# Performance work log

Hardware: AMD Instinct MI355X
Metric: run time of the kernel (lower is better)

Reference implementation:

```python
import jax
import jax.numpy as jnp
from jax import lax
import numpy as np

D_MODEL = 1024
BATCH = 16
SEQ = 256
DEPTH = 2
DEC_BATCH = 2
DEC_SEQ = 4096
PAST_LEN = 512

GRID_W = 64
Q_BLOCK = 128
ROPE_THETA = 10000.0
EPS = 1e-6

GQA_HEADS = 8
GQA_KV_HEADS = 2
GQA_REP = GQA_HEADS // GQA_KV_HEADS
GQA_HEAD_DIM = 64
GQA_WIDTH = GQA_HEADS * GQA_HEAD_DIM
GQA_KV_WIDTH = GQA_KV_HEADS * GQA_HEAD_DIM
GLA_HEADS = 4
GLA_DK = 64
GLA_DV = 128
GLA_WIDTH = GLA_HEADS * GLA_DV
GLA_K_WIDTH = GLA_HEADS * GLA_DK
GLA_RANK = 16
GLA_NORMALIZER = 16.0
GLA_CHUNK = 64
MLA_HEADS = 4
MLA_Q_LORA = 256
MLA_KV_LORA = 256
MLA_NOPE_DIM = 64
MLA_ROPE_DIM = 32
MLA_V_DIM = 128
MLA_WIDTH = MLA_HEADS * MLA_V_DIM

IN_SPLITS = (GQA_WIDTH, GQA_KV_WIDTH, GQA_KV_WIDTH, GQA_WIDTH,
             GLA_K_WIDTH, GLA_K_WIDTH, GLA_WIDTH, GLA_WIDTH, GLA_RANK, GLA_RANK,
             MLA_Q_LORA, MLA_KV_LORA, MLA_ROPE_DIM, MLA_WIDTH,
             D_MODEL, D_MODEL, D_MODEL)
N_IN = sum(IN_SPLITS)


def rms_norm(x, g):
    xf = x.astype(jnp.float32)
    y = xf * lax.rsqrt(jnp.mean(xf * xf, axis=-1, keepdims=True) + EPS)
    return (y * g.astype(jnp.float32)).astype(x.dtype)


def rope_1d(x, pos):
    half = x.shape[-1] // 2
    freqs = ROPE_THETA ** (-jnp.arange(half, dtype=jnp.float32) / half)
    ang = pos[:, None] * freqs
    ang = ang.reshape((1, ang.shape[0]) + (1,) * (x.ndim - 3) + (half,))
    cos, sin = jnp.cos(ang), jnp.sin(ang)
    xf = x.astype(jnp.float32)
    x1, x2 = xf[..., :half], xf[..., half:]
    return jnp.concatenate([x1 * cos - x2 * sin, x1 * sin + x2 * cos], axis=-1).astype(x.dtype)


def axial_rope(x, row, col):
    h = x.shape[-1] // 2
    return jnp.concatenate([rope_1d(x[..., :h], row), rope_1d(x[..., h:], col)], axis=-1)


def block_attention(q, k, v):
    b, nq, g, r, dq = q.shape
    dv = v.shape[-1]
    scale = dq ** -0.5
    qb = q.reshape(b, nq // Q_BLOCK, Q_BLOCK, g, r, dq).swapaxes(0, 1)

    def one_block(qi):
        s = jnp.einsum('bqgrd,bkgd->bgrqk', qi, k).astype(jnp.float32) * scale
        p = jax.nn.softmax(s, axis=-1).astype(v.dtype)
        return jnp.einsum('bgrqk,bkgv->bqgrv', p, v)

    o = lax.map(one_block, qb)
    return o.swapaxes(0, 1).reshape(b, nq, g * r, dv)


def gla_chunked(q, k, v, log_a, s0):
    b, n, h, dk = q.shape
    dv = v.shape[-1]
    nc = n // GLA_CHUNK

    def chunks(t):
        return t.astype(jnp.float32).reshape((b, nc, GLA_CHUNK) + t.shape[2:]).swapaxes(0, 1)

    mask = jnp.tril(jnp.ones((GLA_CHUNK, GLA_CHUNK), dtype=bool))[None, :, :, None, None]

    def step(s, inp):
        qc, kc, vc, gc = inp
        cum = jnp.cumsum(gc, axis=1)
        last = cum[:, -1]
        o_inter = jnp.einsum('bchk,bhkv->bchv', qc * jnp.exp(cum), s)
        decay = jnp.exp(jnp.where(mask, cum[:, :, None] - cum[:, None, :], -jnp.inf))
        att = jnp.einsum('bihk,bjhk,bijhk->bhij', qc, kc, decay)
        o_intra = jnp.einsum('bhij,bjhv->bihv', att, vc)
        s_new = jnp.exp(last)[..., None] * s + jnp.einsum(
            'bjhk,bjhv->bhkv', kc * jnp.exp(last[:, None] - cum), vc)
        return s_new, o_inter + o_intra

    s_fin, o = lax.scan(step, s0.astype(jnp.float32), (chunks(q), chunks(k), chunks(v), chunks(log_a)))
    return o.swapaxes(0, 1).reshape(b, n, h, dv), s_fin


def gla_bidirectional(q, k, v, la_f, la_b, s0_f, s0_b):
    flip = lambda t: jnp.flip(t, axis=1)
    o_f, s_f = gla_chunked(q, k, v, la_f, s0_f)
    o_b, s_b = gla_chunked(flip(q), flip(k), flip(v), flip(la_b), s0_b)
    return o_f + flip(o_b), s_f, s_b


def modulation(cond, w, b):
    m = (jax.nn.silu(cond) @ w + b)[..., None, :]
    return jnp.split(m, 3, axis=-1)


def mixer(h, p, pos, cache):
    bsz, n, _ = h.shape
    z = h @ p['w_in']
    offs = [int(i) for i in np.cumsum(IN_SPLITS)[:-1]]
    (qa, ka, va, ga, qg, kg, vg, gg, rf, rb,
     qlat, kvlat, kr, gc, m1, m2, m3) = jnp.split(z, offs, axis=-1)
    is_ctx = cache is None

    qa = rms_norm(qa.reshape(bsz, n, GQA_KV_HEADS, GQA_REP, GQA_HEAD_DIM), p['g_q_norm'])
    ka = rms_norm(ka.reshape(bsz, n, GQA_KV_HEADS, GQA_HEAD_DIM), p['g_k_norm'])
    va = va.reshape(bsz, n, GQA_KV_HEADS, GQA_HEAD_DIM)
    if is_ctx:
        k_all, v_all = ka, va
    else:
        row, col = pos
        qa = axial_rope(qa, row, col)
        k_all = jnp.concatenate([cache['gqa_k'].astype(h.dtype), axial_rope(ka, row, col)], axis=1)
        v_all = jnp.concatenate([cache['gqa_v'].astype(h.dtype), va], axis=1)
    y_a = block_attention(qa, k_all, v_all).reshape(bsz, n, GQA_WIDTH)
    y_a = (y_a * jax.nn.silu(ga)) @ p['w_o_gqa']

    qg = qg.reshape(bsz, n, GLA_HEADS, GLA_DK) * (GLA_DK ** -0.5)
    kg = kg.reshape(bsz, n, GLA_HEADS, GLA_DK)
    vg = vg.reshape(bsz, n, GLA_HEADS, GLA_DV)
    la_f = jax.nn.log_sigmoid((rf @ p['w_gla_decay_fwd'] + p['b_gla_decay_fwd']).astype(jnp.float32))
    la_b = jax.nn.log_sigmoid((rb @ p['w_gla_decay_bwd'] + p['b_gla_decay_bwd']).astype(jnp.float32))
    la_f = la_f.reshape(bsz, n, GLA_HEADS, GLA_DK) / GLA_NORMALIZER
    la_b = la_b.reshape(bsz, n, GLA_HEADS, GLA_DK) / GLA_NORMALIZER
    if is_ctx:
        s0_f = jnp.zeros((bsz, GLA_HEADS, GLA_DK, GLA_DV), jnp.float32)
        s0_b = s0_f
    else:
        s0_f, s0_b = cache['gla_fwd'], cache['gla_bwd']
    o_g, s_f, s_b = gla_bidirectional(qg, kg, vg, la_f, la_b, s0_f, s0_b)
    o_g = rms_norm(o_g.astype(h.dtype), p['g_gla_out']).reshape(bsz, n, GLA_WIDTH)
    y_b = (o_g * jax.nn.silu(gg)) @ p['w_o_gla']

    cq = (rms_norm(qlat, p['g_mla_q']) @ p['w_mla_uq']).reshape(bsz, n, MLA_HEADS, MLA_NOPE_DIM + MLA_ROPE_DIM)
    q_nope, q_rope = cq[..., :MLA_NOPE_DIM], cq[..., MLA_NOPE_DIM:]
    ckv = rms_norm(kvlat, p['g_mla_kv'])
    if is_ctx:
        ckv_all, kr_all = ckv, kr
    else:
        q_rope = axial_rope(q_rope, row, col)
        kr_lat = axial_rope(kr[:, :, None, :], row, col)[:, :, 0]
        ckv_all = jnp.concatenate([cache['mla_ckv'].astype(h.dtype), ckv], axis=1)
        kr_all = jnp.concatenate([cache['mla_krope'].astype(h.dtype), kr_lat], axis=1)
    nk = ckv_all.shape[1]
    kv = (ckv_all @ p['w_mla_ukv']).reshape(bsz, nk, MLA_HEADS, MLA_NOPE_DIM + MLA_V_DIM)
    k_nope, v_c = kv[..., :MLA_NOPE_DIM], kv[..., MLA_NOPE_DIM:]
    k_c = jnp.concatenate(
        [k_nope, jnp.broadcast_to(kr_all[:, :, None, :], (bsz, nk, MLA_HEADS, MLA_ROPE_DIM))], axis=-1)
    q_c = jnp.concatenate([q_nope, q_rope], axis=-1)[:, :, :, None, :]
    y_c = block_attention(q_c, k_c, v_c).reshape(bsz, n, MLA_WIDTH)
    y_c = (y_c * jax.nn.silu(gc)) @ p['w_o_mla']

    merged = jax.nn.sigmoid(m1) * y_a + jax.nn.sigmoid(m2) * y_b + jax.nn.sigmoid(m3) * y_c
    out = merged @ p['w_out']
    ctx_tensors = (ka, va, ckv, kr, s_f, s_b) if is_ctx else None
    return out, ctx_tensors


def setup_inputs(seed: int = 0) -> dict:
    key = jax.random.key(seed)
    keys = iter(jax.random.split(key, 40))
    L, D = DEPTH, D_MODEL

    def nrm(shape, scale):
        return jax.random.normal(next(keys), shape, jnp.float32) * scale

    return {
        'x_prompt': nrm((BATCH, SEQ, D), 1.0),
        'x_sample': nrm((DEC_BATCH, DEC_SEQ, D), 1.0),
        'cache_gqa_k': nrm((DEC_BATCH, DEPTH, PAST_LEN, GQA_KV_HEADS, GQA_HEAD_DIM), 1.0),
        'cache_gqa_v': nrm((DEC_BATCH, DEPTH, PAST_LEN, GQA_KV_HEADS, GQA_HEAD_DIM), 1.0),
        'cache_mla_ckv': nrm((DEC_BATCH, DEPTH, PAST_LEN, MLA_KV_LORA), 1.0),
        'cache_mla_krope': nrm((DEC_BATCH, DEPTH, PAST_LEN, MLA_ROPE_DIM), 1.0),
        'state_gla_fwd': nrm((DEC_BATCH, DEPTH, GLA_HEADS, GLA_DK, GLA_DV), 0.5),
        'state_gla_bwd': nrm((DEC_BATCH, DEPTH, GLA_HEADS, GLA_DK, GLA_DV), 0.5),
        'c': nrm((DEC_BATCH, D), 1.0),
        'c_ctx': nrm((D,), 1.0),
        'w_mod': nrm((L, D, 3 * D), 0.5 * D ** -0.5),
        'b_mod': nrm((L, 3 * D), 0.02),
        'g_pre': 1.0 + nrm((L, D), 0.02),
        'g_post': 1.0 + nrm((L, D), 0.02),
        'w_in': nrm((L, D, N_IN), D ** -0.5),
        'g_q_norm': 1.0 + nrm((L, GQA_HEAD_DIM), 0.02),
        'g_k_norm': 1.0 + nrm((L, GQA_HEAD_DIM), 0.02),
        'w_gla_decay_fwd': nrm((L, GLA_RANK, GLA_K_WIDTH), GLA_RANK ** -0.5),
        'b_gla_decay_fwd': nrm((L, GLA_K_WIDTH), 0.1),
        'w_gla_decay_bwd': nrm((L, GLA_RANK, GLA_K_WIDTH), GLA_RANK ** -0.5),
        'b_gla_decay_bwd': nrm((L, GLA_K_WIDTH), 0.1),
        'g_gla_out': 1.0 + nrm((L, GLA_DV), 0.02),
        'g_mla_q': 1.0 + nrm((L, MLA_Q_LORA), 0.02),
        'g_mla_kv': 1.0 + nrm((L, MLA_KV_LORA), 0.02),
        'w_mla_uq': nrm((L, MLA_Q_LORA, MLA_HEADS * (MLA_NOPE_DIM + MLA_ROPE_DIM)), MLA_Q_LORA ** -0.5),
        'w_mla_ukv': nrm((L, MLA_KV_LORA, MLA_HEADS * (MLA_NOPE_DIM + MLA_V_DIM)), MLA_KV_LORA ** -0.5),
        'w_o_gqa': nrm((L, GQA_WIDTH, D), GQA_WIDTH ** -0.5),
        'w_o_gla': nrm((L, GLA_WIDTH, D), GLA_WIDTH ** -0.5),
        'w_o_mla': nrm((L, MLA_WIDTH, D), MLA_WIDTH ** -0.5),
        'w_out': nrm((L, D, D), D ** -0.5),
    }

# ... rest of the reference not shown
```

## Files before the change

kernel.hip:

```cpp
#include <hip/hip_runtime.h>
#include <hip/hip_cooperative_groups.h>
#include <cstdio>
namespace cg = cooperative_groups;

typedef unsigned short bfr;
typedef __attribute__((ext_vector_type(8))) short bf16x8;
typedef __attribute__((ext_vector_type(4))) float f32x4;
typedef __attribute__((ext_vector_type(4))) unsigned u32x4;
typedef __attribute__((ext_vector_type(2))) unsigned u32x2;

#define NROWS 12288
#define NCTX 4096
#define ZLD 6976
#define LDT 72
#define SMEM_SHORTS (4 * 128 * LDT)

#define C_QA 0
#define C_KA 512
#define C_VA 640
#define C_GA 768
#define C_QG 1280
#define C_KG 1536
#define C_VG 1792
#define C_GG 2304
// ... 256 lines not shown
      asm volatile("s_waitcnt vmcnt(0)" ::: "memory");
    }
    __builtin_amdgcn_s_barrier();
    if (kt + 3 < nk) issue(kt + 3);
    const bfr* Ps = sm + (kt & 3) * STG;
    const bfr* Qs = Ps + 4096;
    bf16x8 pf[4], qf[NQ];
#pragma unroll
    for (int m = 0; m < 4; m++) pf[m] = *(const bf16x8*)(Ps + (wr * 64 + m * 16 + l15) * 32 + pos);
#pragma unroll
    for (int n = 0; n < NQ; n++) qf[n] = *(const bf16x8*)(Qs + (wc * 16 * NQ + n * 16 + l15) * 32 + pos);
#pragma unroll
    for (int m = 0; m < 4; m++)
#pragma unroll
      for (int n = 0; n < NQ; n++) acc[m][n] = mfma16(pf[m], qf[n], acc[m][n]);
  }
  __syncthreads();
}

template <int NQ>
__device__ __forceinline__ void gemm256x128(const bfr* __restrict__ P, long ldp, int pmax,
                                            const bfr* __restrict__ Q, long ldq, int K,
                                            f32x4 (&acc)[8][NQ], bfr* sm) {
  constexpr int QI = NQ / 2;
  constexpr int STG = 8192 + QI * 2048;
  const int tid = TIDX, lane = tid & 63, wid = tid >> 6;
  const int wr = wid >> 1, wc = wid & 1;
  const int l15 = lane & 15, g = lane >> 4;
  const bfr* pp[4];
  const bfr* qp[QI];
  {
    const int r0 = tid >> 2;
    const int c = (tid & 3) ^ (((tid >> 5) & 1) * 3);
#pragma unroll
    for (int i = 0; i < 4; i++) pp[i] = P + (long)min(r0 + 64 * i, pmax - 1) * ldp + c * 8;
#pragma unroll
    for (int i = 0; i < QI; i++) qp[i] = Q + (long)(r0 + 64 * i) * ldq + c * 8;
  }
  const int nk = K >> 5;
  auto issue = [&](int T, int stg) {
    bfr* nb_ = sm + stg * STG;
    glds16(pp[0] + T * 32, nb_ + tid * 8);
    glds16(pp[1] + T * 32, nb_ + 2048 + tid * 8);
    glds16(pp[2] + T * 32, nb_ + 4096 + tid * 8);
    glds16(pp[3] + T * 32, nb_ + 6144 + tid * 8);
#pragma unroll
    for (int i = 0; i < QI; i++) glds16(qp[i] + T * 32, nb_ + 8192 + i * 2048 + tid * 8);
  };
  issue(0, 0);
  issue(1, 1);
  const int pos = (g ^ (((l15 >> 3) & 1) * 3)) * 8;
  int st = 0;
  for (int kt = 0; kt < nk; kt++) {
    if (kt + 1 < nk) {
      if (QI == 2) asm volatile("s_waitcnt vmcnt(6)" ::: "memory"); else asm volatile("s_waitcnt vmcnt(5)" ::: "memory");
    } else {
      asm volatile("s_waitcnt vmcnt(0)" ::: "memory");
    }
    __builtin_amdgcn_s_barrier();
    if (kt + 2 < nk) issue(kt + 2, st == 0 ? 2 : st - 1);
    const bfr* Ps = sm + st * STG;
    const bfr* Qs = Ps + 8192;
    st = (st == 2) ? 0 : st + 1;
    bf16x8 qf[NQ], pf[8];
#pragma unroll
    for (int n = 0; n < NQ; n++) qf[n] = *(const bf16x8*)(Qs + (wc * 16 * NQ + n * 16 + l15) * 32 + pos);
#pragma unroll
    for (int m = 0; m < 8; m++) pf[m] = *(const bf16x8*)(Ps + (wr * 128 + m * 16 + l15) * 32 + pos);
#pragma unroll
    for (int m = 0; m < 8; m++)
#pragma unroll
      for (int n = 0; n < NQ; n++) acc[m][n] = mfma16(pf[m], qf[n], acc[m][n]);
    __builtin_amdgcn_sched_group_barrier(0x100, NQ + 2, 0);
#pragma unroll
    for (int i = 0; i < 6; i++) {
      __builtin_amdgcn_sched_group_barrier(0x008, NQ, 0);
      __builtin_amdgcn_sched_group_barrier(0x100, 1, 0);
    }
    __builtin_amdgcn_sched_group_barrier(0x008, 2 * NQ, 0);
  }
  __syncthreads();
}

template <int NQ, bool PIPE>
__device__ __forceinline__ void gemm128k64(const bfr* __restrict__ P, long ldp, int pmax,
                                           const bfr* __restrict__ Q, long ldq, int K,
                                           f32x4 (&acc)[4][NQ], bfr* sm) {
  constexpr int STG = 8192 + 2048 * NQ;
  const int tid = TIDX, lane = tid & 63, wid = tid >> 6;
  const int wr = wid >> 1, wc = wid & 1;
  const int l15 = lane & 15, g = lane >> 4;
  const bfr* pp[4];
  const bfr* qp[NQ];
  {
    const int r0 = tid >> 3;
    const int c = (tid & 7) ^ ((tid >> 4) & 7);
#pragma unroll
    for (int i = 0; i < 4; i++) pp[i] = P + (long)min(r0 + 32 * i, pmax - 1) * ldp + c * 8;
#pragma unroll
    for (int i = 0; i < NQ; i++) qp[i] = Q + (long)(r0 + 32 * i) * ldq + c * 8;
  }
  const int nk = K >> 6;
#pragma unroll
  for (int i = 0; i < 4; i++) glds16(pp[i], sm + i * 2048 + tid * 8);
#pragma unroll
  for (int i = 0; i < NQ; i++) glds16(qp[i], sm + 8192 + i * 2048 + tid * 8);
  const int swz = l15 >> 1;
  for (int kt = 0; kt < nk; kt++) {
    asm volatile("s_waitcnt vmcnt(0)" ::: "memory");
    __builtin_amdgcn_s_barrier();
    if (kt + 1 < nk) {
      bfr* nb = sm + ((kt + 1) & 1) * STG;
#pragma unroll
      for (int i = 0; i < 4; i++) glds16(pp[i] + (kt + 1) * 64, nb + i * 2048 + tid * 8);
#pragma unroll
      for (int i = 0; i < NQ; i++) glds16(qp[i] + (kt + 1) * 64, nb + 8192 + i * 2048 + tid * 8);
    }
    const bfr* Ps = sm + (kt & 1) * STG;
    const bfr* Qs = Ps + 8192;
    if (PIPE) {
      bf16x8 pf[2][4], qf[2][NQ];
#pragma unroll
      for (int kk = 0; kk < 2; kk++) {
        const int pos = ((kk * 4 + g) ^ swz) * 8;
#pragma unroll
        for (int m = 0; m < 4; m++) pf[kk][m] = *(const bf16x8*)(Ps + (wr * 64 + m * 16 + l15) * 64 + pos);
#pragma unroll
        for (int n = 0; n < NQ; n++) qf[kk][n] = *(const bf16x8*)(Qs + (wc * 16 * NQ + n * 16 + l15) * 64 + pos);
      }
#pragma unroll
      for (int kk = 0; kk < 2; kk++)
#pragma unroll
        for (int m = 0; m < 4; m++)
#pragma unroll
          for (int n = 0; n < NQ; n++) acc[m][n] = mfma16(pf[kk][m], qf[kk][n], acc[m][n]);
      __builtin_amdgcn_sched_group_barrier(0x100, 4 + NQ, 0);
#pragma unroll
      for (int i = 0; i < 4 + NQ; i++) {
        __builtin_amdgcn_sched_group_barrier(0x008, NQ == 4 ? 2 : 1, 0);
        __builtin_amdgcn_sched_group_barrier(0x100, 1, 0);
      }
      __builtin_amdgcn_sched_group_barrier(0x008, NQ == 4 ? 16 : 10, 0);
    } else {
#pragma unroll
      for (int kk = 0; kk < 2; kk++) {
        bf16x8 pf[4], qf[NQ];
        const int pos = ((kk * 4 + g) ^ swz) * 8;
#pragma unroll
        for (int m = 0; m < 4; m++) pf[m] = *(const bf16x8*)(Ps + (wr * 64 + m * 16 + l15) * 64 + pos);
#pragma unroll
        for (int n = 0; n < NQ; n++) qf[n] = *(const bf16x8*)(Qs + (wc * 16 * NQ + n * 16 + l15) * 64 + pos);
#pragma unroll
        for (int m = 0; m < 4; m++)
#pragma unroll
          for (int n = 0; n < NQ; n++) acc[m][n] = mfma16(pf[m], qf[n], acc[m][n]);
      }
    }
  }
  __syncthreads();
}

__device__ __forceinline__ void phase_s0(const Params& p, bfr* sm) {
  const int tid = TIDX;
  float* rope = (float*)(p.ws + WS_ROPE);
  for (int idx = blockIdx.x * 256 + tid; idx < 1536; idx += gridDim.x * 256) {
    if (idx < 1024) {
      int pos = idx >> 4, i = idx & 15;
      float fr = powf(10000.f, -(float)i / 16.f);
      float a = (float)pos * fr;
      rope[idx] = cosf(a);
      rope[1024 + idx] = sinf(a);
    } else {
      int j = idx - 1024;
      int pos = j >> 3, i = j & 7;
      float fr = powf(10000.f, -(float)i / 8.f);
      float a = (float)pos * fr;
      rope[2048 + j] = cosf(a);
      rope[2560 + j] = sinf(a);
    }
  }
  float* smf = (float*)sm;
  float* modp = (float*)(p.ws + WS_MODP);
  for (int it = blockIdx.x; it < 768; it += gridDim.x) {
    int l = it / 384, rem = it % 384, cgp = rem >> 3, ks = rem & 7;
    int col = cgp * 64 + (tid & 63), kq = tid >> 6;
    const float* w = p.in[10] + (long)l * 1024 * 3072 + col;
    float a0 = 0.f, a1 = 0.f, a2 = 0.f;
    int k0 = ks * 128 + kq * 32;
#pragma unroll 8
    for (int k = k0; k < k0 + 32; k++) {
      float wv = w[(long)k * 3072];
      a0 += siluf(p.in[9][k]) * wv;
      a1 += siluf(p.in[8][k]) * wv;
      a2 += siluf(p.in[8][1024 + k]) * wv;
    }
    smf[(kq * 3 + 0) * 64 + (tid & 63)] = a0;
    smf[(kq * 3 + 1) * 64 + (tid & 63)] = a1;
    smf[(kq * 3 + 2) * 64 + (tid & 63)] = a2;
    __syncthreads();
    if (tid < 192) {
      int c = tid >> 6, cc = tid & 63;
      float s = smf[(0 * 3 + c) * 64 + cc] + smf[(1 * 3 + c) * 64 + cc] + smf[(2 * 3 + c) * 64 + cc] + smf[(3 * 3 + c) * 64 + cc];
      modp[((ks * 2 + l) * 3 + c) * 3072 + cgp * 64 + cc] = s;
    }
    __syncthreads();
  }
}

__device__ __forceinline__ void phase_s1(const Params& p) {
  float* modp = (float*)(p.ws + WS_MODP);
  float* mod = (float*)(p.ws + WS_MOD);
  for (int idx = blockIdx.x * 256 + TIDX; idx < 2 * 3 * 3072; idx += gridDim.x * 256) {
    int l = idx / 9216, n = idx % 3072;
    float s = p.in[11][l * 3072 + n];
#pragma unroll
    for (int ks = 0; ks < 8; ks++) s += modp[ks * 18432 + idx];
    mod[idx] = s;
  }
}

__device__ __forceinline__ void wconv_tile(const float* __restrict__ src, int K, int N, bfr* __restrict__ dst,
                                           int tk, int tn, float* smf) {
  bfr* sT = (bfr*)smf;
  const int tid = TIDX;
  const int n4 = (tid & 15) * 4, kb = tid >> 4;
#pragma unroll
  for (int i = 0; i < 4; i++) {
    int k = kb + 16 * i;
    float4 v = *(const float4*)(src + (long)(tk * 64 + k) * N + tn * 64 + n4);
    sT[(n4 + 0) * 72 + k] = f2bf(v.x);
    sT[(n4 + 1) * 72 + k] = f2bf(v.y);
    sT[(n4 + 2) * 72 + k] = f2bf(v.z);
    sT[(n4 + 3) * 72 + k] = f2bf(v.w);
  }
  __syncthreads();
#pragma unroll
  for (int i = 0; i < 2; i++) {
    int c = tid + 256 * i;
    int n = c >> 3, kc = c & 7;
    *(u32x4*)(dst + (long)(tn * 64 + n) * K + tk * 64 + kc * 8) = *(const u32x4*)(sT + n * 72 + kc * 8);
// ... 3 lines not shown

#define WCONV_ITEMS 2456
__device__ __forceinline__ void wconv_phase(const Params& p, int l, bfr* sm) {
  float* smf = (float*)sm;
  for (int item0 = blockIdx.x; item0 < WCONV_ITEMS; item0 += gridDim.x) {
    int item = item0;
    const float* src;
    bfr* dst;
    int K, N, tk, tn;
    if (item < 1744) {
      src = p.in[14] + (long)l * 1024 * 6976; K = 1024; N = 6976; dst = (bfr*)(p.ws + WS_WIN); tk = item & 15; tn = item >> 4;
    } else if (item < 1768) {
      item -= 1744;
      src = p.in[24] + (long)l * 256 * 384; K = 256; N = 384; dst = (bfr*)(p.ws + WS_WUQ); tk = item & 3; tn = item >> 2;
    } else if (item < 1816) {
      item -= 1768;
      src = p.in[25] + (long)l * 256 * 768; K = 256; N = 768; dst = (bfr*)(p.ws + WS_WUKV); tk = item & 3; tn = item >> 2;
    } else if (item < 2200) {
      item -= 1816;
      int w = item >> 7, it = item & 127;
      src = (w == 0 ? p.in[26] : (w == 1 ? p.in[27] : p.in[28])) + (long)l * 512 * 1024;
      K = 512; N = 1024; dst = (bfr*)(p.ws + WS_WOA + (unsigned long)w * 1048576ul); tk = it & 7; tn = it >> 3;
    } else {
      item -= 2200;
      src = p.in[29] + (long)l * 1024 * 1024; K = 1024; N = 1024; dst = (bfr*)(p.ws + WS_WOUT); tk = item & 15; tn = item >> 4;
    }
    wconv_tile(src, K, N, dst, tk, tn, smf);
  }
}

__device__ __forceinline__ void phase_prenorm0(const Params& p) {
  const int lane = TIDX & 63;
  const float* mod = (const float*)(p.ws + WS_MOD);
  bfr* H = (bfr*)(p.ws + WS_R1);
  for (int row = blockIdx.x * 4 + (TIDX >> 6); row < NROWS; row += gridDim.x * 4) {
    const float* x = xrow(p, row);
    const float* md = mod + (0 * 3 + row_cond(row)) * 3072;
    float4 v[4];
    float ss = 0.f;
#pragma unroll
    for (int i = 0; i < 4; i++) {
      v[i] = *(const float4*)(x + i * 256 + lane * 4);
      ss += v[i].x * v[i].x + v[i].y * v[i].y + v[i].z * v[i].z + v[i].w * v[i].w;
    }
    ss = wave_sum(ss);
    float rs = rsqrtf(ss * (1.f / 1024.f) + 1e-6f);
#pragma unroll
    for (int i = 0; i < 4; i++) {
      int n = i * 256 + lane * 4;
      float4 g = *(const float4*)(p.in[12] + n);
      float4 sh = *(const float4*)(md + n);
      float4 sc = *(const float4*)(md + 1024 + n);
      float h0 = v[i].x * rs * g.x * (1.f + sc.x) + sh.x;
      float h1 = v[i].y * rs * g.y * (1.f + sc.y) + sh.y;
      float h2 = v[i].z * rs * g.z * (1.f + sc.z) + sh.z;
      float h3 = v[i].w * rs * g.w * (1.f + sc.w) + sh.w;
      u32x2 o;
      o.x = pack2(h0, h1);
      o.y = pack2(h2, h3);
      *(u32x2*)(H + (long)row * 1024 + n) = o;
    }
  }
}

__device__ __forceinline__ unsigned xcc_id() { return (unsigned)__builtin_amdgcn_s_getreg((3 << 11) | 20) & 7u; }
template <class CountF>
__device__ __forceinline__ int xq_take(unsigned* ctr, int& q, int& tried, unsigned first, CountF cnt) {
  unsigned j = first;
  for (;;) {
    if (j < (unsigned)cnt(q)) return (q << 20) | (int)j;
    q = (q + 1) & 7;
    if (++tried >= 8) return -1;
    j = atomicAdd(ctr + q * 16, 1u);
  }
}

__device__ __forceinline__ void phase_inproj(const Params& p, int l, bfr* sm, int* s_item, int slot) {
  const bfr* H = (const bfr*)(p.ws + WS_R1);
  const bfr* W = (const bfr*)(p.ws + WS_WIN);
  bfr* Z = (bfr*)(p.ws + WS_Z);
  const int tid = TIDX;
  const int lane = tid & 63, wid = tid >> 6, wr = wid >> 1, wc = wid & 1;
  unsigned* ctr = (unsigned*)(p.ws + WS_CTR) + slot * 128;
  auto cnt = [](int q) { return 96 * ((55 * (q + 1)) / 8 - (55 * q) / 8); };
  int q = (int)xcc_id(), tried = 0;
  unsigned nxt = 0;
  if (tid == 0) nxt = atomicAdd(ctr + q * 16, 1u);
  for (;;) {
    if (tid == 0) *s_item = xq_take(ctr, q, tried, nxt, cnt);
    __syncthreads();
    const int it = *s_item;
    __syncthreads();
    if (it < 0) break;
    const int qq = it >> 20, j = it & 0xfffff;
    if (tid == 0) nxt = atomicAdd(ctr + q * 16, 1u);
    const int tn0 = (55 * qq) / 8, w = (55 * (qq + 1)) / 8 - tn0;
    const int tm = j / w, tn = tn0 + j % w;
    f32x4 acc[4][4];
#pragma unroll
    for (int a = 0; a < 4; a++)
#pragma unroll
      for (int b = 0; b < 4; b++) acc[a][b] = (f32x4){0.f, 0.f, 0.f, 0.f};
    gemm128k64<4, true>(W + (long)tn * 128 * 1024, 1024, ZLD - tn * 128, H + (long)tm * 128 * 1024, 1024, 1024, acc, sm);
    {
      const int g = lane >> 4, l15 = lane & 15;
#pragma unroll
      for (int pi = 0; pi < 4; pi++)
#pragma unroll
        for (int qi = 0; qi < 4; qi++) {
          u32x2 o;
          o.x = pack2(acc[pi][qi][0], acc[pi][qi][1]);
          o.y = pack2(acc[pi][qi][2], acc[pi][qi][3]);
          *(u32x2*)(sm + (wc * 64 + qi * 16 + l15) * 136 + wr * 64 + pi * 16 + g * 4) = o;
        }
      __syncthreads();
      const int ncol = (ZLD - tn * 128) >> 3;
#pragma unroll
      for (int i = 0; i < 8; i++) {
        int c = tid + 256 * i;
        int row = c >> 4, c16 = c & 15;
        if (c16 < ncol)
          *(u32x4*)(Z + (long)(tm * 128 + row) * ZLD + tn * 128 + c16 * 8) = *(const u32x4*)(sm + row * 136 + c16 * 8);
      }
      __syncthreads();
    }
  }
}

__device__ __forceinline__ void unpack8(u32x4 v, float* x) {
  x[0] = lo16(v.x); x[1] = hi16(v.x); x[2] = lo16(v.y); x[3] = hi16(v.y);
  x[4] = lo16(v.z); x[5] = hi16(v.z); x[6] = lo16(v.w); x[7] = hi16(v.w);
}
__device__ __forceinline__ u32x4 pack8(const float* y) {
  u32x4 o;
  o.x = pack2(y[0], y[1]); o.y = pack2(y[2], y[3]); o.z = pack2(y[4], y[5]); o.w = pack2(y[6], y[7]);
  return o;
}

__device__ __forceinline__ void phase_rowpost(const Params& p, int l) {
  const int lane = TIDX & 63;
  bfr* Z = (bfr*)(p.ws + WS_Z);
  const float* rope = (const float*)(p.ws + WS_ROPE);
  bfr* VTA = (bfr*)(p.ws + WS_VTA);
  bfr* KCA = (bfr*)(p.ws + WS_KCA);
  bfr* CKVC = (bfr*)(p.ws + WS_CKVC);
  bfr* KRC = (bfr*)(p.ws + WS_KRC);
  float* out = p.out;
  for (int row = blockIdx.x * 4 + (TIDX >> 6); row < NROWS + 1024; row += gridDim.x * 4) {
    if (row < NROWS) {
      const bool lat = row >= NCTX;
      const int bc = row >> 8, tc = row & 255;
      const int bl = (row - NCTX) >> 12, tl = (row - NCTX) & 4095;
      const int prow = tl >> 6, pcol = tl & 63;
      bfr* z = Z + (long)row * ZLD;
      {
        float x[8];
        unpack8(*(const u32x4*)(z + C_QA + lane * 8), x);
        float ss = 0.f;
#pragma unroll
        for (int e = 0; e < 8; e++) ss += x[e] * x[e];
        ss += __shfl_xor(ss, 1); ss += __shfl_xor(ss, 2); ss += __shfl_xor(ss, 4);
        float rs = rsqrtf(ss * (1.f / 64.f) + 1e-6f);
        int sub = lane & 7;
        const float* g = p.in[15] + l * 64 + sub * 8;
#pragma unroll
        for (int e = 0; e < 8; e++) x[e] = x[e] * rs * g[e];
        if (lat) {
          int pos = (sub >> 2) ? pcol : prow;
          bool hi = (sub & 2) != 0;
          int i0 = (sub & 1) * 8;
#pragma unroll
          for (int e = 0; e < 8; e++) {
            float yp = __shfl_xor(x[e], 2);
            float c = rope[pos * 16 + i0 + e], s = rope[1024 + pos * 16 + i0 + e];
            x[e] = hi ? (yp * s + x[e] * c) : (x[e] * c - yp * s);
          }
        }
        const float qs = 0.125f * 1.4426950408889634f;
#pragma unroll
        for (int e = 0; e < 8; e++) x[e] *= qs;
        *(u32x4*)(z + C_QA + lane * 8) = pack8(x);
      }
      {
        int L = lane & 15;
        float x[8];
        unpack8(*(const u32x4*)(z + C_KA + L * 8), x);
        float ss = 0.f;
#pragma unroll
        for (int e = 0; e < 8; e++) ss += x[e] * x[e];
        ss += __shfl_xor(ss, 1); ss += __shfl_xor(ss, 2); ss += __shfl_xor(ss, 4);
        float rs = rsqrtf(ss * (1.f / 64.f) + 1e-6f);
        int sub = L & 7;
        const float* g = p.in[16] + l * 64 + sub * 8;
#pragma unroll
        for (int e = 0; e < 8; e++) x[e] = x[e] * rs * g[e];
        if (lat) {
          int pos = (sub >> 2) ? pcol : prow;
          bool hi = (sub & 2) != 0;
          int i0 = (sub & 1) * 8;
#pragma unroll
          for (int e = 0; e < 8; e++) {
            float yp = __shfl_xor(x[e], 2);
            float c = rope[pos * 16 + i0 + e], s = rope[1024 + pos * 16 + i0 + e];
            x[e] = hi ? (yp * s + x[e] * c) : (x[e] * c - yp * s);
          }
// ... 766 lines not shown
      ov.x = pack2(y0, y1);
      ov.y = pack2(y2, y3);
      if (!dry) *(u32x2*)(gp + d * 16) = ov;
    }
  }
}

__device__ __forceinline__ void phase_mixers(const Params& p, int l, bfr* sm, int* s_item, int dry) {
  unsigned* ctr = (unsigned*)(p.ws + WS_CTR) + (2 + l + 2 * dry) * 128;
  auto cnt = [](int) { return 184; };
  int q = (int)xcc_id(), tried = 0;
  for (;;) {
    if (TIDX == 0) {
      unsigned first = atomicAdd(ctr + q * 16, 1u);
      *s_item = xq_take(ctr, q, tried, first, cnt);
    }
    __syncthreads();
    const int it = *s_item;
    __syncthreads();
    if (it < 0) break;
    const int x = it >> 20, j = it & 0xfffff;
    int kind, a0, a1, a2, a3 = 0;
    if (j < 4) {
      int idx = x * 4 + j;
      kind = 3; a0 = idx >> 4; a1 = (idx >> 2) & 3; a2 = (idx >> 1) & 1; a3 = idx & 1;
    } else if (j < 36) {
      kind = 1; a0 = 16 + (x >> 2); a1 = x & 3; a2 = (j - 4) * 128;
    } else if (j < 96) {
      int i = j - 36;
      kind = 2; a0 = 16 + (x >> 2); a1 = ((x >> 1) & 1) * 4 + (x & 1) * 2 + (i >> 5); a2 = (i & 31) * 128;
    } else if (j < 104) {
      int k = j - 96;
      int i = 60 + (k >> 1);
      kind = 4; a0 = 16 + (x >> 2); a1 = ((x >> 1) & 1) * 4 + (x & 1) * 2 + (i >> 5); a2 = (i & 31) * 128 + (k & 1) * 64;
    } else if (j < 136) {
      int i = j - 104;
      kind = 0; a0 = 2 * x + (i >> 4); a1 = (i >> 2) & 3; a2 = (i >> 1) & 1; a3 = i & 1;
    } else if (j < 152) {
      int i = j - 136;
      kind = 1; a0 = 2 * x + (i >> 3); a1 = (i >> 1) & 3; a2 = (i & 1) * 128;
    } else {
      int i = j - 152;
      kind = 2; a0 = 2 * x + (i >> 4); a1 = (i >> 1) & 7; a2 = (i & 1) * 128;
    }
#ifdef PROBE_MIXKIND
    if (dry && ((PROBE_MIXKIND == 1) != (kind == 0 || kind == 3))) continue;
#endif
    if (kind == 0) gla_item<64>(p, l, a0, a1, a2, a3, sm);
    else if (kind == 3) gla_chain_item(p, l, a0, a1, a2, a3, sm);
    else if (kind == 1) attn_item<96, 128, true, 2>(p, a0, a1, a2, sm, dry);
    else if (kind == 2) attn_item<64, 64, false, 2>(p, a0, a1, a2, sm, dry);
    else attn_item<64, 64, false, 1>(p, a0, a1, a2, sm, dry);
  }
}

__device__ __forceinline__ void phase_gla_out(const Params& p, int l) {
  const int lane = TIDX & 63;
  bfr* Z = (bfr*)(p.ws + WS_Z);
  const bfr* OF = (const bfr*)(p.ws + WS_R1);
  const bfr* OB = OF + (long)NROWS * 512;
  for (int row = blockIdx.x * 4 + (TIDX >> 6); row < NROWS; row += gridDim.x * 4) {
    float a[8], c[8], gt[8];
    unpack8(*(const u32x4*)(OF + (long)row * 512 + lane * 8), a);
    unpack8(*(const u32x4*)(OB + (long)row * 512 + lane * 8), c);
    bfr* gp = Z + (long)row * ZLD + C_GG + lane * 8;
    unpack8(*(const u32x4*)gp, gt);
    float ss = 0.f;
#pragma unroll
    for (int e = 0; e < 8; e++) {
      a[e] = bf2f(f2bf(a[e] + c[e]));
      ss += a[e] * a[e];
    }
    ss += __shfl_xor(ss, 1); ss += __shfl_xor(ss, 2); ss += __shfl_xor(ss, 4); ss += __shfl_xor(ss, 8);
    float rs = rsqrtf(ss * (1.f / 128.f) + 1e-6f);
    const float* gg = p.in[21] + l * 128 + (lane & 15) * 8;
#pragma unroll
    for (int e = 0; e < 8; e++) a[e] = a[e] * rs * gg[e] * siluf(gt[e]);
    *(u32x4*)gp = pack8(a);
  }
}

template <int NQ>
__device__ __forceinline__ void merge_tile(const Params& p, bfr* sm, int tn, int tok0) {
  bfr* Z = (bfr*)(p.ws + WS_Z);
  bfr* MG = (bfr*)(p.ws + WS_R1);
  const int lane = TIDX & 63, wid = TIDX >> 6, wr = wid >> 1, wc = wid & 1, g = lane >> 4;
  f32x4 totl[4][NQ];
#pragma unroll
  for (int a = 0; a < 4; a++)
#pragma unroll
    for (int b = 0; b < NQ; b++) totl[a][b] = (f32x4){0.f, 0.f, 0.f, 0.f};
#pragma unroll 1
  for (int seg = 0; seg < 3; seg++) {
    f32x4 acc[4][NQ];
#pragma unroll
    for (int a = 0; a < 4; a++)
#pragma unroll
      for (int b = 0; b < NQ; b++) acc[a][b] = (f32x4){0.f, 0.f, 0.f, 0.f};
    int ycol = seg == 0 ? C_GA : (seg == 1 ? C_GG : C_GC);
    int mcol = C_M1 + seg * 1024;
    const bfr* W = (const bfr*)(p.ws + WS_WOA + (unsigned long)seg * 1048576ul) + (long)tn * 128 * 512;
    gemm128k64<NQ, false>(W, 512, 128, Z + (long)tok0 * ZLD + ycol, ZLD, 512, acc, sm);
#pragma unroll
    for (int pi = 0; pi < 4; pi++) {
      int n0 = tn * 128 + wr * 64 + pi * 16 + g * 4;
#pragma unroll
      for (int qi = 0; qi < NQ; qi++) {
        int tok = tok0 + wc * 16 * NQ + qi * 16 + (lane & 15);
        u32x2 mr = *(const u32x2*)(Z + (long)tok * ZLD + mcol + n0);
        totl[pi][qi][0] += sigmf(lo16(mr.x)) * acc[pi][qi][0];
        totl[pi][qi][1] += sigmf(hi16(mr.x)) * acc[pi][qi][1];
        totl[pi][qi][2] += sigmf(lo16(mr.y)) * acc[pi][qi][2];
        totl[pi][qi][3] += sigmf(hi16(mr.y)) * acc[pi][qi][3];
      }
    }
  }
#pragma unroll
  for (int pi = 0; pi < 4; pi++) {
    int n0 = tn * 128 + wr * 64 + pi * 16 + g * 4;
#pragma unroll
    for (int qi = 0; qi < NQ; qi++) {
      int tok = tok0 + wc * 16 * NQ + qi * 16 + (lane & 15);
      u32x2 o;
      o.x = pack2(totl[pi][qi][0], totl[pi][qi][1]);
      o.y = pack2(totl[pi][qi][2], totl[pi][qi][3]);
      *(u32x2*)(MG + (long)tok * 1024 + n0) = o;
    }
  }
}

__device__ __forceinline__ void phase_merge(const Params& p, bfr* sm) {
  for (int t = blockIdx.x; t < 1024; t += gridDim.x) {
    if (t < 512) {
      merge_tile<4>(p, sm, t & 7, (t >> 3) * 128);
    } else {
      int u = t - 512;
      int full = 512 + (u >> 1);
      merge_tile<2>(p, sm, full & 7, (full >> 3) * 128 + (u & 1) * 64);
    }
  }
}

template <int NQ>
__device__ __forceinline__ void outproj_tile(const Params& p, bfr* sm, int tn, int tok0) {
  const bfr* MG = (const bfr*)(p.ws + WS_R1);
  float* OUT = (float*)(p.ws + WS_Z);
  const int lane = TIDX & 63, wid = TIDX >> 6, wr = wid >> 1, wc = wid & 1, g = lane >> 4;
  f32x4 acc[4][NQ];
#pragma unroll
  for (int a = 0; a < 4; a++)
#pragma unroll
    for (int b = 0; b < NQ; b++) acc[a][b] = (f32x4){0.f, 0.f, 0.f, 0.f};
  gemm128k64<NQ, true>((const bfr*)(p.ws + WS_WOUT) + (long)tn * 128 * 1024, 1024, 128, MG + (long)tok0 * 1024, 1024, 1024, acc, sm);
#pragma unroll
  for (int pi = 0; pi < 4; pi++) {
    int n0 = tn * 128 + wr * 64 + pi * 16 + g * 4;
#pragma unroll
    for (int qi = 0; qi < NQ; qi++) {
      int tok = tok0 + wc * 16 * NQ + qi * 16 + (lane & 15);
      *(float4*)(OUT + (long)tok * 1024 + n0) = make_float4(acc[pi][qi][0], acc[pi][qi][1], acc[pi][qi][2], acc[pi][qi][3]);
    }
  }
}
__device__ __forceinline__ void phase_outproj(const Params& p, bfr* sm) {
  for (int t = blockIdx.x; t < 1024; t += gridDim.x) {
    if (t < 512) {
      outproj_tile<4>(p, sm, t & 7, (t >> 3) * 128);
    } else {
      int u = t - 512;
      int full = 512 + (u >> 1);
      outproj_tile<2>(p, sm, full & 7, (full >> 3) * 128 + (u & 1) * 64);
    }
  }
}

__device__ __forceinline__ void phase_post(const Params& p, int l) {
  const int lane = TIDX & 63;
  const float* mod = (const float*)(p.ws + WS_MOD);
  const float* OUT = (const float*)(p.ws + WS_Z);
  bfr* H = (bfr*)(p.ws + WS_R1);
  for (int row = blockIdx.x * 4 + (TIDX >> 6); row < NROWS; row += gridDim.x * 4) {
    const float* x = (l == 0) ? xrow(p, row) : (p.out + (long)row * 1024);
    const float* md = mod + (l * 3 + row_cond(row)) * 3072;
    float4 v[4];
    float ss = 0.f;
#pragma unroll
    for (int i = 0; i < 4; i++) {
      v[i] = *(const float4*)(OUT + (long)row * 1024 + i * 256 + lane * 4);
      ss += v[i].x * v[i].x + v[i].y * v[i].y + v[i].z * v[i].z + v[i].w * v[i].w;
    }
    ss = wave_sum(ss);
    float rs = rsqrtf(ss * (1.f / 1024.f) + 1e-6f);
    float ss2 = 0.f;
#pragma unroll
    for (int i = 0; i < 4; i++) {
      int n = i * 256 + lane * 4;
      float4 g = *(const float4*)(p.in[13] + l * 1024 + n);
      float4 gt = *(const float4*)(md + 2048 + n);
      float4 xv = *(const float4*)(x + n);
      v[i].x = xv.x + gt.x * (v[i].x * rs * g.x);
      v[i].y = xv.y + gt.y * (v[i].y * rs * g.y);
      v[i].z = xv.z + gt.z * (v[i].z * rs * g.z);
      v[i].w = xv.w + gt.w * (v[i].w * rs * g.w);
      *(float4*)(p.out + (long)row * 1024 + n) = v[i];
      ss2 += v[i].x * v[i].x + v[i].y * v[i].y + v[i].z * v[i].z + v[i].w * v[i].w;
    }
    if (l == 0) {
      ss2 = wave_sum(ss2);
      float rs2 = rsqrtf(ss2 * (1.f / 1024.f) + 1e-6f);
      const float* md1 = mod + (1 * 3 + row_cond(row)) * 3072;
#pragma unroll
      for (int i = 0; i < 4; i++) {
        int n = i * 256 + lane * 4;
        float4 g = *(const float4*)(p.in[12] + 1024 + n);
        float4 sh = *(const float4*)(md1 + n);
        float4 sc = *(const float4*)(md1 + 1024 + n);
        float h0 = v[i].x * rs2 * g.x * (1.f + sc.x) + sh.x;
        float h1 = v[i].y * rs2 * g.y * (1.f + sc.y) + sh.y;
        float h2 = v[i].z * rs2 * g.z * (1.f + sc.z) + sh.z;
        float h3 = v[i].w * rs2 * g.w * (1.f + sc.w) + sh.w;
        u32x2 o;
        o.x = pack2(h0, h1);
        o.y = pack2(h2, h3);
        *(u32x2*)(H + (long)row * 1024 + n) = o;
      }
    }
  }
}

__global__ void __launch_bounds__(256, 2) fwd_megakernel(Params p) {
  __shared__ __attribute__((aligned(16))) bfr sm[SMEM_SHORTS + 16];
  int* s_item_p = (int*)(sm + SMEM_SHORTS + 8);
  cg::grid_group grid = cg::this_grid();
  if (threadIdx.x == 0) { ((unsigned*)(sm + SMEM_SHORTS))[0] = 0u; ((unsigned*)(sm + SMEM_SHORTS))[1] = 0u; }
  __syncthreads();
  XcdBarrier xb = xcd_barrier_post((unsigned*)(p.ws + WS_BAR), (volatile LAS unsigned*)(sm + SMEM_SHORTS));
  if (p.ws == nullptr) grid.sync();
  (void)xb;
#define GSYNC1 do { XcdBarrier b_; b_.bar = (unsigned*)(p.ws + WS_BAR); b_.x = xb_xcc_id(); \
                    b_.st = (volatile LAS unsigned*)(sm + SMEM_SHORTS); xcd_barrier(b_); } while (0)
#ifdef PROBE_SYNC
#define GSYNC do { GSYNC1; GSYNC1; } while (0)
#else
#define GSYNC GSYNC1
#endif
// ... 105 lines not shown
```

Baseline: 1.492 ms.

## Widen in-projection tiles to 160 columns and stage merge/outproj epilogues through LDS

The input-projection GEMM switches from 128x128 to 160x128 output tiles, cutting the number of column tiles from 55 to 44 to reduce tile count and reload overhead. The merge GEMM now prefetches its sigmoid-gate tile into shared memory during the final k-iteration instead of reading it scattered from global memory. Merge and out-projection epilogues go through LDS so global stores are full-row coalesced vectors. These changes add more shared-memory usage, extra barriers and more accumulator registers in the in-projection, which may lower occupancy.

```diff
diff --git a/kernel.hip b/kernel.hip
--- a/kernel.hip
+++ b/kernel.hip
@@ -362,10 +362,10 @@
   __syncthreads();
 }
 
-template <int NQ, bool PIPE>
+template <int NQ, bool PIPE, bool TAIL = false>
 __device__ __forceinline__ void gemm128k64(const bfr* __restrict__ P, long ldp, int pmax,
                                            const bfr* __restrict__ Q, long ldq, int K,
-                                           f32x4 (&acc)[4][NQ], bfr* sm) {
+                                           f32x4 (&acc)[4][NQ], bfr* sm, const bfr* tail_src = nullptr, long tail_ld = 0) {
   constexpr int STG = 8192 + 2048 * NQ;
   const int tid = TIDX, lane = tid & 63, wid = tid >> 6;
   const int wr = wid >> 1, wc = wid & 1;
@@ -395,6 +395,11 @@
       for (int i = 0; i < 4; i++) glds16(pp[i] + (kt + 1) * 64, nb + i * 2048 + tid * 8);
 #pragma unroll
       for (int i = 0; i < NQ; i++) glds16(qp[i] + (kt + 1) * 64, nb + 8192 + i * 2048 + tid * 8);
+    } else if (TAIL) {
+      bfr* nb = sm + ((kt + 1) & 1) * STG;
+      const bfr* ts = tail_src + (long)(tid >> 4) * tail_ld + (((tid & 15) ^ ((tid >> 4) & 15)) * 8);
+#pragma unroll
+      for (int i = 0; i < 2 * NQ; i++) glds16(ts + (long)(16 * i) * tail_ld, nb + i * 2048 + tid * 8);
     }
     const bfr* Ps = sm + (kt & 1) * STG;
     const bfr* Qs = Ps + 8192;
@@ -436,6 +441,68 @@
           for (int n = 0; n < NQ; n++) acc[m][n] = mfma16(pf[m], qf[n], acc[m][n]);
       }
     }
+  }
+  if (TAIL) asm volatile("s_waitcnt vmcnt(0)" ::: "memory");
+  __syncthreads();
+}
+
+__device__ __forceinline__ void gemm160x128(const bfr* __restrict__ P, long ldp, int pmax,
+                                            const bfr* __restrict__ Q, long ldq, int K,
+                                            f32x4 (&acc)[5][4], bfr* sm) {
+  constexpr int STG = 160 * 64 + 128 * 64;
+  const int tid = TIDX, lane = tid & 63, wid = tid >> 6;
+  const int wr = wid >> 1, wc = wid & 1;
+  const int l15 = lane & 15, g = lane >> 4;
+  const bfr* pp[5];
+  const bfr* qp[4];
+  {
+    const int r0 = tid >> 3;
+    const int c = (tid & 7) ^ ((tid >> 4) & 7);
+#pragma unroll
+    for (int i = 0; i < 5; i++) pp[i] = P + (long)min(r0 + 32 * i, pmax - 1) * ldp + c * 8;
+#pragma unroll
+    for (int i = 0; i < 4; i++) qp[i] = Q + (long)(r0 + 32 * i) * ldq + c * 8;
+  }
+  const int nk = K >> 6;
+#pragma unroll
+  for (int i = 0; i < 5; i++) glds16(pp[i], sm + i * 2048 + tid * 8);
+#pragma unroll
+  for (int i = 0; i < 4; i++) glds16(qp[i], sm + 10240 + i * 2048 + tid * 8);
+  const int swz = l15 >> 1;
+  for (int kt = 0; kt < nk; kt++) {
+    asm volatile("s_waitcnt vmcnt(0)" ::: "memory");
+    __builtin_amdgcn_s_barrier();
+    if (kt + 1 < nk) {
+      bfr* nb = sm + ((kt + 1) & 1) * STG;
+#pragma unroll
+      for (int i = 0; i < 5; i++) glds16(pp[i] + (kt + 1) * 64, nb + i * 2048 + tid * 8);
+#pragma unroll
+      for (int i = 0; i < 4; i++) glds16(qp[i] + (kt + 1) * 64, nb + 10240 + i * 2048 + tid * 8);
+    }
+    const bfr* Ps = sm + (kt & 1) * STG;
+    const bfr* Qs = Ps + 10240;
+    bf16x8 pf[2][5], qf[2][4];
+#pragma unroll
+    for (int kk = 0; kk < 2; kk++) {
+      const int pos = ((kk * 4 + g) ^ swz) * 8;
+#pragma unroll
+      for (int m = 0; m < 5; m++) pf[kk][m] = *(const bf16x8*)(Ps + (wr * 80 + m * 16 + l15) * 64 + pos);
+#pragma unroll
+      for (int n = 0; n < 4; n++) qf[kk][n] = *(const bf16x8*)(Qs + (wc * 64 + n * 16 + l15) * 64 + pos);
+    }
+#pragma unroll
+    for (int kk = 0; kk < 2; kk++)
+#pragma unroll
+      for (int m = 0; m < 5; m++)
+#pragma unroll
+        for (int n = 0; n < 4; n++) acc[m][n] = mfma16(pf[kk][m], qf[kk][n], acc[m][n]);
+    __builtin_amdgcn_sched_group_barrier(0x100, 9, 0);
+#pragma unroll
+    for (int i = 0; i < 9; i++) {
+      __builtin_amdgcn_sched_group_barrier(0x008, 2, 0);
+      __builtin_amdgcn_sched_group_barrier(0x100, 1, 0);
+    }
+    __builtin_amdgcn_sched_group_barrier(0x008, 22, 0);
   }
   __syncthreads();
 }
@@ -605,7 +672,7 @@
   const int tid = TIDX;
   const int lane = tid & 63, wid = tid >> 6, wr = wid >> 1, wc = wid & 1;
   unsigned* ctr = (unsigned*)(p.ws + WS_CTR) + slot * 128;
-  auto cnt = [](int q) { return 96 * ((55 * (q + 1)) / 8 - (55 * q) / 8); };
+  auto cnt = [](int q) { return 96 * ((44 * (q + 1)) / 8 - (44 * q) / 8); };
   int q = (int)xcc_id(), tried = 0;
   unsigned nxt = 0;
   if (tid == 0) nxt = atomicAdd(ctr + q * 16, 1u);
@@ -617,33 +684,33 @@
     if (it < 0) break;
     const int qq = it >> 20, j = it & 0xfffff;
     if (tid == 0) nxt = atomicAdd(ctr + q * 16, 1u);
-    const int tn0 = (55 * qq) / 8, w = (55 * (qq + 1)) / 8 - tn0;
+    const int tn0 = (44 * qq) / 8, w = (44 * (qq + 1)) / 8 - tn0;
     const int tm = j / w, tn = tn0 + j % w;
-    f32x4 acc[4][4];
-#pragma unroll
-    for (int a = 0; a < 4; a++)
+    f32x4 acc[5][4];
+#pragma unroll
+    for (int a = 0; a < 5; a++)
 #pragma unroll
       for (int b = 0; b < 4; b++) acc[a][b] = (f32x4){0.f, 0.f, 0.f, 0.f};
-    gemm128k64<4, true>(W + (long)tn * 128 * 1024, 1024, ZLD - tn * 128, H + (long)tm * 128 * 1024, 1024, 1024, acc, sm);
+    gemm160x128(W + (long)tn * 160 * 1024, 1024, ZLD - tn * 160, H + (long)tm * 128 * 1024, 1024, 1024, acc, sm);
     {
       const int g = lane >> 4, l15 = lane & 15;
 #pragma unroll
-      for (int pi = 0; pi < 4; pi++)
+      for (int pi = 0; pi < 5; pi++)
 #pragma unroll
         for (int qi = 0; qi < 4; qi++) {
           u32x2 o;
           o.x = pack2(acc[pi][qi][0], acc[pi][qi][1]);
           o.y = pack2(acc[pi][qi][2], acc[pi][qi][3]);
-          *(u32x2*)(sm + (wc * 64 + qi * 16 + l15) * 136 + wr * 64 + pi * 16 + g * 4) = o;
+          *(u32x2*)(sm + (wc * 64 + qi * 16 + l15) * 168 + wr * 80 + pi * 16 + g * 4) = o;
         }
       __syncthreads();
-      const int ncol = (ZLD - tn * 128) >> 3;
-#pragma unroll
-      for (int i = 0; i < 8; i++) {
+      const int ncol = min(20, (ZLD - tn * 160) >> 3);
+#pragma unroll
+      for (int i = 0; i < 10; i++) {
         int c = tid + 256 * i;
-        int row = c >> 4, c16 = c & 15;
+        int row = c / 20, c16 = c % 20;
         if (c16 < ncol)
-          *(u32x4*)(Z + (long)(tm * 128 + row) * ZLD + tn * 128 + c16 * 8) = *(const u32x4*)(sm + row * 136 + c16 * 8);
+          *(u32x4*)(Z + (long)(tm * 128 + row) * ZLD + tn * 160 + c16 * 8) = *(const u32x4*)(sm + row * 168 + c16 * 8);
       }
       __syncthreads();
     }
@@ -1576,9 +1643,11 @@
 
 template <int NQ>
 __device__ __forceinline__ void merge_tile(const Params& p, bfr* sm, int tn, int tok0) {
+  constexpr int STG = 8192 + 2048 * NQ;
   bfr* Z = (bfr*)(p.ws + WS_Z);
   bfr* MG = (bfr*)(p.ws + WS_R1);
-  const int lane = TIDX & 63, wid = TIDX >> 6, wr = wid >> 1, wc = wid & 1, g = lane >> 4;
+  const int tid = TIDX;
+  const int lane = tid & 63, wid = tid >> 6, wr = wid >> 1, wc = wid & 1, g = lane >> 4, l15 = lane & 15;
   f32x4 totl[4][NQ];
 #pragma unroll
   for (int a = 0; a < 4; a++)
@@ -1594,33 +1663,41 @@
     int ycol = seg == 0 ? C_GA : (seg == 1 ? C_GG : C_GC);
     int mcol = C_M1 + seg * 1024;
     const bfr* W = (const bfr*)(p.ws + WS_WOA + (unsigned long)seg * 1048576ul) + (long)tn * 128 * 512;
-    gemm128k64<NQ, false>(W, 512, 128, Z + (long)tok0 * ZLD + ycol, ZLD, 512, acc, sm);
+    gemm128k64<NQ, false, true>(W, 512, 128, Z + (long)tok0 * ZLD + ycol, ZLD, 512, acc, sm,
+                                Z + (long)tok0 * ZLD + mcol + tn * 128, ZLD);
+    const bfr* gt = sm;
 #pragma unroll
     for (int pi = 0; pi < 4; pi++) {
-      int n0 = tn * 128 + wr * 64 + pi * 16 + g * 4;
+      const int nl = wr * 64 + pi * 16 + g * 4;
 #pragma unroll
       for (int qi = 0; qi < NQ; qi++) {
-        int tok = tok0 + wc * 16 * NQ + qi * 16 + (lane & 15);
-        u32x2 mr = *(const u32x2*)(Z + (long)tok * ZLD + mcol + n0);
+        const int tl = wc * 16 * NQ + qi * 16 + l15;
+        u32x2 mr = *(const u32x2*)(gt + tl * 128 + (((nl >> 3) ^ (tl & 15)) * 8) + (nl & 4));
         totl[pi][qi][0] += sigmf(lo16(mr.x)) * acc[pi][qi][0];
         totl[pi][qi][1] += sigmf(hi16(mr.x)) * acc[pi][qi][1];
         totl[pi][qi][2] += sigmf(lo16(mr.y)) * acc[pi][qi][2];
         totl[pi][qi][3] += sigmf(hi16(mr.y)) * acc[pi][qi][3];
       }
     }
-  }
-#pragma unroll
-  for (int pi = 0; pi < 4; pi++) {
-    int n0 = tn * 128 + wr * 64 + pi * 16 + g * 4;
+    __syncthreads();
+  }
+#pragma unroll
+  for (int pi = 0; pi < 4; pi++)
 #pragma unroll
     for (int qi = 0; qi < NQ; qi++) {
-      int tok = tok0 + wc * 16 * NQ + qi * 16 + (lane & 15);
       u32x2 o;
       o.x = pack2(totl[pi][qi][0], totl[pi][qi][1]);
       o.y = pack2(totl[pi][qi][2], totl[pi][qi][3]);
-      *(u32x2*)(MG + (long)tok * 1024 + n0) = o;
-    }
-  }
+      *(u32x2*)(sm + (wc * 16 * NQ + qi * 16 + l15) * 136 + wr * 64 + pi * 16 + g * 4) = o;
+    }
+  __syncthreads();
+#pragma unroll
+  for (int i = 0; i < 2 * NQ; i++) {
+    int c = tid + 256 * i;
+    int row = c >> 4, c16 = c & 15;
+    *(u32x4*)(MG + (long)(tok0 + row) * 1024 + tn * 128 + c16 * 8) = *(const u32x4*)(sm + row * 136 + c16 * 8);
+  }
+  __syncthreads();
 }
 
 __device__ __forceinline__ void phase_merge(const Params& p, bfr* sm) {
@@ -1639,22 +1716,28 @@
 __device__ __forceinline__ void outproj_tile(const Params& p, bfr* sm, int tn, int tok0) {
   const bfr* MG = (const bfr*)(p.ws + WS_R1);
   float* OUT = (float*)(p.ws + WS_Z);
-  const int lane = TIDX & 63, wid = TIDX >> 6, wr = wid >> 1, wc = wid & 1, g = lane >> 4;
+  const int tid = TIDX;
+  const int lane = tid & 63, wid = tid >> 6, wr = wid >> 1, wc = wid & 1, g = lane >> 4, l15 = lane & 15;
   f32x4 acc[4][NQ];
 #pragma unroll
   for (int a = 0; a < 4; a++)
 #pragma unroll
     for (int b = 0; b < NQ; b++) acc[a][b] = (f32x4){0.f, 0.f, 0.f, 0.f};
   gemm128k64<NQ, true>((const bfr*)(p.ws + WS_WOUT) + (long)tn * 128 * 1024, 1024, 128, MG + (long)tok0 * 1024, 1024, 1024, acc, sm);
-#pragma unroll
-  for (int pi = 0; pi < 4; pi++) {
-    int n0 = tn * 128 + wr * 64 + pi * 16 + g * 4;
-#pragma unroll
-    for (int qi = 0; qi < NQ; qi++) {
-      int tok = tok0 + wc * 16 * NQ + qi * 16 + (lane & 15);
-      *(float4*)(OUT + (long)tok * 1024 + n0) = make_float4(acc[pi][qi][0], acc[pi][qi][1], acc[pi][qi][2], acc[pi][qi][3]);
-    }
-  }
+  float* smf = (float*)sm;
+#pragma unroll
+  for (int pi = 0; pi < 4; pi++)
+#pragma unroll
+    for (int qi = 0; qi < NQ; qi++)
+      *(f32x4*)(smf + (wc * 16 * NQ + qi * 16 + l15) * 132 + wr * 64 + pi * 16 + g * 4) = acc[pi][qi];
+  __syncthreads();
+#pragma unroll
+  for (int i = 0; i < 4 * NQ; i++) {
+    int c = tid + 256 * i;
+    int row = c >> 5, c16 = c & 31;
+    *(f32x4*)(OUT + (long)(tok0 + row) * 1024 + tn * 128 + c16 * 4) = *(const f32x4*)(smf + row * 132 + c16 * 4);
+  }
+  __syncthreads();
 }
 __device__ __forceinline__ void phase_outproj(const Params& p, bfr* sm) {
   for (int t = blockIdx.x; t < 1024; t += gridDim.x) {
```

Result: faster. 1.446 ms (-3.1%).
